# Optimization experiments

Measured on AMD Instinct MI355X. Metric: run time of the kernel, lower is better.

## Reference

```python
import jax
import jax.numpy as jnp
from jax import lax

D_MODEL = 1024
BATCH = 2
SEQ = 8192
DEPTH = 2
DEC_BATCH = 8
DEC_SEQ = 16
PAST_LEN = 4096

CHUNK = 64
LEFT_CHUNKS = 8
ATT_WINDOW = LEFT_CHUNKS * CHUNK
BAND = (LEFT_CHUNKS + 1) * CHUNK
N_HEADS_A = 8
HEAD_DIM_A = 64
WIDTH_A = N_HEADS_A * HEAD_DIM_A
REL_CLIP = 256
N_HEADS_B = 4
HEAD_DIM_B = 128
WIDTH_B = N_HEADS_B * HEAD_DIM_B
MIX_WIDTH = WIDTH_A + WIDTH_B
D_FF = 2816
CONV_W = 3
EPS = 1e-6
IN_SPLITS = (WIDTH_A, 2 * WIDTH_A, 3 * WIDTH_A,
             3 * WIDTH_A + WIDTH_B, 3 * WIDTH_A + 2 * WIDTH_B, 3 * WIDTH_A + 3 * WIDTH_B,
             3 * WIDTH_A + 4 * WIDTH_B, 3 * WIDTH_A + 4 * WIDTH_B + N_HEADS_B)
D_IN = 3 * WIDTH_A + 4 * WIDTH_B + 2 * N_HEADS_B


def rms_norm(x, g):
    xf = x.astype(jnp.float32)
    y = xf * lax.rsqrt(jnp.mean(xf * xf, axis=-1, keepdims=True) + EPS)
    return (y * g.astype(jnp.float32)).astype(x.dtype)


def rel_bias(rel_table, q_pos, k_pos):
    idx = jnp.clip(q_pos[:, None] - k_pos[None, :], -REL_CLIP, REL_CLIP) + REL_CLIP
    return rel_table[:, idx].astype(jnp.float32)


def band_attention_prompt(q, k, v, rel_table):
    B, S = q.shape[:2]
    n_chunks = S // CHUNK
    qc = q.reshape(B, n_chunks, CHUNK, N_HEADS_A, HEAD_DIM_A)
    pad = ((0, 0), (ATT_WINDOW, 0), (0, 0), (0, 0))
    kp = jnp.pad(k, pad).reshape(B, n_chunks + LEFT_CHUNKS, CHUNK, N_HEADS_A, HEAD_DIM_A)
    vp = jnp.pad(v, pad).reshape(B, n_chunks + LEFT_CHUNKS, CHUNK, N_HEADS_A, HEAD_DIM_A)
    band_idx = jnp.arange(n_chunks)[:, None] + jnp.arange(LEFT_CHUNKS + 1)[None, :]
    kb = kp[:, band_idx].reshape(B, n_chunks, BAND, N_HEADS_A, HEAD_DIM_A)
    vb = vp[:, band_idx].reshape(B, n_chunks, BAND, N_HEADS_A, HEAD_DIM_A)
    s = jnp.einsum('bcqhd,bckhd->bhcqk', qc, kb, preferred_element_type=jnp.float32)
    s = s * (HEAD_DIM_A ** -0.5)
    bias = rel_bias(rel_table, ATT_WINDOW + jnp.arange(CHUNK), jnp.arange(BAND))
    s = s + bias[None, :, None]
    valid = (jnp.arange(n_chunks)[:, None] + jnp.arange(BAND)[None, :] // CHUNK) >= LEFT_CHUNKS
    s = jnp.where(valid[None, None, :, None, :], s, -jnp.inf)
    p = jax.nn.softmax(s, axis=-1).astype(v.dtype)
    o = jnp.einsum('bhcqk,bckhd->bcqhd', p, vb)
    return o.reshape(B, S, WIDTH_A)


def band_attention_step(q, k, v, k_cache, v_cache, rel_table):
    B, S = q.shape[:2]
    L = k_cache.shape[2]
    kk = jnp.concatenate([k_cache.astype(k.dtype), k.transpose(0, 2, 1, 3)], axis=2)
    vv = jnp.concatenate([v_cache.astype(v.dtype), v.transpose(0, 2, 1, 3)], axis=2)
    s = jnp.einsum('bqhd,bhkd->bhqk', q, kk, preferred_element_type=jnp.float32)
    s = s * (HEAD_DIM_A ** -0.5) + rel_bias(rel_table, L + jnp.arange(S), jnp.arange(L + S))[None]
    p = jax.nn.softmax(s, axis=-1).astype(v.dtype)
    o = jnp.einsum('bhqk,bhkd->bqhd', p, vv)
    return o.reshape(B, S, WIDTH_A)


def mlstm_block(carry, inp):
    c_prev, n_prev, m_prev = carry
    q, k, v, ig, lf = inp
    L = q.shape[2]
    b = jnp.cumsum(lf, axis=-1)
    causal = jnp.tril(jnp.ones((L, L), dtype=bool))
    d_mat = b[..., :, None] - b[..., None, :] + ig[..., None, :]
    d_mat = jnp.where(causal, d_mat, -jnp.inf)
    inter = b + m_prev[..., None]
    m_t = jnp.maximum(inter, jnp.max(d_mat, axis=-1))
    w_intra = jnp.exp(d_mat - m_t[..., None])
    w_inter = jnp.exp(inter - m_t)
    qk = jnp.einsum('bhtd,bhsd->bhts', q, k) * w_intra
    num = jnp.einsum('bhts,bhse->bhte', qk, v) + w_inter[..., None] * jnp.einsum('bhtd,bhde->bhte', q, c_prev)
    den = jnp.sum(qk, axis=-1) + w_inter * jnp.einsum('bhtd,bhd->bht', q, n_prev)
    h = num / jnp.maximum(jnp.abs(den), jnp.exp(-m_t))[..., None]
    m_new = m_t[..., -1]
    w_s = jnp.exp(b[..., -1:] - b + ig - m_new[..., None])
    decay = jnp.exp(b[..., -1] + m_prev - m_new)
    c_new = decay[..., None, None] * c_prev + jnp.einsum('bhs,bhsd,bhse->bhde', w_s, k, v)
    n_new = decay[..., None] * n_prev + jnp.einsum('bhs,bhsd->bhd', w_s, k)
    return (c_new, n_new, m_new), h


def mlstm_sequence(q, k, v, ig, lf, c0, n0, m0):
    B, H, S, d = q.shape
    carry0 = (c0.astype(jnp.float32), n0.astype(jnp.float32), m0.astype(jnp.float32))
    if S <= CHUNK:
        carry, h = mlstm_block(carry0, (q, k, v, ig, lf))
        return h, carry
    nb = S // CHUNK

    def to_blocks(t):
        return jnp.moveaxis(t.reshape((B, H, nb, CHUNK) + t.shape[3:]), 2, 0)

    xs = (to_blocks(q), to_blocks(k), to_blocks(v), to_blocks(ig), to_blocks(lf))
    carry, hb = lax.scan(mlstm_block, carry0, xs)
    h = jnp.moveaxis(hb, 0, 2).reshape(B, H, S, d)
    return h, carry


def conv_ffn(h, buf, w_up, w_conv, b_conv, w_down):
    S = h.shape[1]
    u = h @ w_up
    ext = jnp.concatenate([buf.astype(u.dtype), u], axis=1)
    y = b_conv
    for j in range(CONV_W):
        y = y + ext[:, j:j + S] * w_conv[j]
    gate, up = jnp.split(y, 2, axis=-1)
    out = (jax.nn.gelu(gate, approximate=True) * up) @ w_down
    return out, ext[:, S:]


def layer(x, k_cache, v_cache, c0, n0, m0, conv_buf, norm_g, w_in, b_i, b_f, rel_table,
          g_att, g_mlstm, w_out, w_up, w_conv, b_conv, w_down):
    B, S, _ = x.shape
    h = rms_norm(x, norm_g[0])
    z = h @ w_in
    qa, ka, va, qb, kb, vb, ob, ib, fb = jnp.split(z, IN_SPLITS, axis=-1)
    qa = qa.reshape(B, S, N_HEADS_A, HEAD_DIM_A)
    ka = ka.reshape(B, S, N_HEADS_A, HEAD_DIM_A)
    va = va.reshape(B, S, N_HEADS_A, HEAD_DIM_A)
    if k_cache is None:
        att = band_attention_prompt(qa, ka, va, rel_table)
        keep = min(ATT_WINDOW, S)
        new_k = ka[:, S - keep:].transpose(0, 2, 1, 3)
        new_v = va[:, S - keep:].transpose(0, 2, 1, 3)
    else:
        att = band_attention_step(qa, ka, va, k_cache, v_cache, rel_table)
        new_k = ka.transpose(0, 2, 1, 3)
        new_v = va.transpose(0, 2, 1, 3)
    att = rms_norm(att, g_att)

    def heads_b(t):
        return t.reshape(B, S, N_HEADS_B, HEAD_DIM_B).transpose(0, 2, 1, 3).astype(jnp.float32)

    qh = heads_b(qb)
    kh = heads_b(kb) * (HEAD_DIM_B ** -0.5)
    vh = heads_b(vb)
    ig = (ib + b_i).astype(jnp.float32).transpose(0, 2, 1)
    lf = jax.nn.log_sigmoid((fb + b_f).astype(jnp.float32)).transpose(0, 2, 1)
    hb, (c1, n1, m1) = mlstm_sequence(qh, kh, vh, ig, lf, c0, n0, m0)
    hb = hb * lax.rsqrt(jnp.mean(hb * hb, axis=-1, keepdims=True) + EPS)
    hb = hb.transpose(0, 2, 1, 3).reshape(B, S, WIDTH_B)
    mlstm_out = (hb * g_mlstm.astype(jnp.float32) * jax.nn.sigmoid(ob.astype(jnp.float32))).astype(x.dtype)

    mix = jnp.concatenate([att, mlstm_out], axis=-1) @ w_out
    x = x + rms_norm(mix, norm_g[1])
    ffn, new_buf = conv_ffn(rms_norm(x, norm_g[2]), conv_buf, w_up, w_conv, b_conv, w_down)
    x = x + rms_norm(ffn, norm_g[3])
    return x, new_k, new_v, c1, n1, m1, new_buf


def setup_inputs(seed: int = 0) -> dict:
    key = jax.random.key(seed)
    ks = jax.random.split(key, 20)
    att_cache = min(ATT_WINDOW, PAST_LEN)
    f32 = jnp.float32
    nrm = lambda k, shape, s: (jax.random.normal(k, shape, f32) * s)
    return {
        "x_prompt": nrm(ks[0], (BATCH, SEQ, D_MODEL), 1.0),
        "x_sample": nrm(ks[1], (DEC_BATCH, DEC_SEQ, D_MODEL), 1.0),
        "cache_k_att": nrm(ks[2], (DEPTH, DEC_BATCH, N_HEADS_A, att_cache, HEAD_DIM_A), 1.0),
        "cache_v_att": nrm(ks[3], (DEPTH, DEC_BATCH, N_HEADS_A, att_cache, HEAD_DIM_A), 1.0),
        "state_mlstm_c": nrm(ks[4], (DEPTH, DEC_BATCH, N_HEADS_B, HEAD_DIM_B, HEAD_DIM_B), 0.1),
        "state_mlstm_n": nrm(ks[5], (DEPTH, DEC_BATCH, N_HEADS_B, HEAD_DIM_B), 0.1),
        "state_mlstm_m": nrm(ks[6], (DEPTH, DEC_BATCH, N_HEADS_B), 0.5),
        "cache_ffn_conv": nrm(ks[7], (DEPTH, DEC_BATCH, CONV_W - 1, 2 * D_FF), 1.0),
        "norm_g": 1.0 + nrm(ks[8], (DEPTH, 4, D_MODEL), 0.05),
        "w_in": nrm(ks[9], (DEPTH, D_MODEL, D_IN), D_MODEL ** -0.5),
        "b_i": nrm(ks[10], (DEPTH, N_HEADS_B), 0.1),
        "b_f": jnp.linspace(3.0, 6.0, N_HEADS_B, dtype=f32)[None, :] + nrm(ks[11], (DEPTH, N_HEADS_B), 0.1),
        "rel_table": nrm(ks[12], (DEPTH, N_HEADS_A, 2 * REL_CLIP + 1), 0.5),
        "g_att": 1.0 + nrm(ks[13], (DEPTH, WIDTH_A), 0.05),
        "g_mlstm": 1.0 + nrm(ks[14], (DEPTH, WIDTH_B), 0.05),
        "w_out": nrm(ks[15], (DEPTH, MIX_WIDTH, D_MODEL), MIX_WIDTH ** -0.5),
        "w_up": nrm(ks[16], (DEPTH, D_MODEL, 2 * D_FF), D_MODEL ** -0.5),
        "w_conv": nrm(ks[17], (DEPTH, CONV_W, 2 * D_FF), CONV_W ** -0.5),
        "b_conv": nrm(ks[18], (DEPTH, 2 * D_FF), 0.02),
        "w_down": nrm(ks[19], (DEPTH, D_FF, D_MODEL), D_FF ** -0.5),
    }


def reference(x_prompt, x_sample, cache_k_att, cache_v_att, state_mlstm_c, state_mlstm_n,
              state_mlstm_m, cache_ffn_conv, norm_g, w_in, b_i, b_f, rel_table, g_att, g_mlstm,
              w_out, w_up, w_conv, b_conv, w_down):
    bp = x_prompt.shape[0]
    c_zero = jnp.zeros((bp, N_HEADS_B, HEAD_DIM_B, HEAD_DIM_B), jnp.float32)
    n_zero = jnp.zeros((bp, N_HEADS_B, HEAD_DIM_B), jnp.float32)
    m_zero = jnp.zeros((bp, N_HEADS_B), jnp.float32)
    buf_zero = jnp.zeros((bp, CONV_W - 1, 2 * D_FF), x_prompt.dtype)
    xp = x_prompt
    xs = x_sample
    pk, pv, pc, pn, pm, pconv = [], [], [], [], [], []
    sk, sv, sc, sn, sm, sconv = [], [], [], [], [], []
    for l in range(DEPTH):
        xp, k1, v1, c1, n1, m1, b1 = layer(
            xp, None, None, c_zero, n_zero, m_zero, buf_zero, norm_g[l], w_in[l], b_i[l], b_f[l],
            rel_table[l], g_att[l], g_mlstm[l], w_out[l], w_up[l], w_conv[l], b_conv[l], w_down[l])
        pk.append(k1); pv.append(v1); pc.append(c1); pn.append(n1); pm.append(m1); pconv.append(b1)
        xs, k2, v2, c2, n2, m2, b2 = layer(
            xs, cache_k_att[l], cache_v_att[l], state_mlstm_c[l], state_mlstm_n[l], state_mlstm_m[l],
            cache_ffn_conv[l], norm_g[l], w_in[l], b_i[l], b_f[l], rel_table[l], g_att[l], g_mlstm[l],
            w_out[l], w_up[l], w_conv[l], b_conv[l], w_down[l])
        sk.append(k2); sv.append(v2); sc.append(c2); sn.append(n2); sm.append(m2); sconv.append(b2)
    k_att_prompt = jnp.stack(pk)
    v_att_prompt = jnp.stack(pv)
    mlstm_c_prompt = jnp.stack(pc)
    mlstm_n_prompt = jnp.stack(pn)
    mlstm_m_prompt = jnp.stack(pm)
    ffn_conv_prompt = jnp.stack(pconv)
    k_att_sample = jnp.stack(sk)
    v_att_sample = jnp.stack(sv)
    mlstm_c_sample = jnp.stack(sc)
    mlstm_n_sample = jnp.stack(sn)
# ... rest of the reference not shown
```

## Files before the change

kernel.hip:

```cpp
#include <hip/hip_runtime.h>
#include <hip/hip_cooperative_groups.h>
#include <cstdio>
#include <cstdint>
#include <cmath>
namespace cg = cooperative_groups;

namespace pg8 {
#define PG8_LAS __attribute__((address_space(3)))
typedef unsigned short bf16_t;
typedef short bf16x8 __attribute__((ext_vector_type(8)));
typedef float f32x4 __attribute__((ext_vector_type(4)));
typedef unsigned u32x4 __attribute__((ext_vector_type(4)));
constexpr int BM = 256, BK = 64, HALF = 128, HTB = HALF * BK * 2  , STAGE_BYTES = 8 * HTB, NXCD = 8, WGM = 8;

__host__ __device__ __forceinline__ int lds_byte(int r, int c) { const int st = (r >> 4) * 2 + (c >> 5), rr = r & 15, cc = c & 31, ob = rr * 64 + cc * 2; return st * 1024 + (ob ^ (((ob >> 9) & 1) << 5)); }
__host__ __device__ __forceinline__ void stage_rc(int b, int& R, int& C) { const int st = b / 1024, sb = b % 1024, swz = sb ^ (((sb >> 9) & 1) << 5); R = (st >> 1) * 16 + swz / 64; C = (st & 1) * 32 + (swz % 64) / 2; }
__host__ __device__ __forceinline__ int perm32(int rho) { const int n = rho >> 4, i = rho & 15; return 8 * (i >> 2) + 4 * n + (i & 3); }

struct Unit { int pm, pn; };
struct Gemm { const bf16_t* A; const bf16_t* Bt; int M, N, K; };

struct StaticOrder {
    int nM, nN, nwg, G, c;
    __host__ __device__ void init(int M, int N, int G_, int c_) { nM = M / BM; nN = N / BM; nwg = nM * nN; G = G_; c = c_; }
// ... 339 lines not shown
    for (int j = 0; j < 2; ++j) { xn[j] = (u32x4){0u, 0u, 0u, 0u}; fn[j] = xn[j]; xn2[j] = xn[j]; fn2[j] = xn[j]; }
    if (gw < MVALID) ROWS_LOAD(gw, vn, xn, fn);
    if (gw + NGW < MVALID) ROWS_LOAD(gw + NGW, vn2, xn2, fn2);
    for (int m = gw; m < MVALID; m += NGW) {
        float v[16], f[16];
#pragma unroll
        for (int j = 0; j < 2; ++j) {
            if (first) {
#pragma unroll
                for (int k = 0; k < 4; ++k) { v[8 * j + k] = vn[2 * j][k]; v[8 * j + 4 + k] = vn[2 * j + 1][k]; }
            } else { v[8 * j] = bflo(xn[j].x); v[8 * j + 1] = bfhi(xn[j].x); v[8 * j + 2] = bflo(xn[j].y); v[8 * j + 3] = bfhi(xn[j].y); v[8 * j + 4] = bflo(xn[j].z); v[8 * j + 5] = bfhi(xn[j].z); v[8 * j + 6] = bflo(xn[j].w); v[8 * j + 7] = bfhi(xn[j].w); }
            f[8 * j] = bflo(fn[j].x); f[8 * j + 1] = bfhi(fn[j].x); f[8 * j + 2] = bflo(fn[j].y); f[8 * j + 3] = bfhi(fn[j].y); f[8 * j + 4] = bflo(fn[j].z); f[8 * j + 5] = bfhi(fn[j].z); f[8 * j + 6] = bflo(fn[j].w); f[8 * j + 7] = bfhi(fn[j].w);
        }
#pragma unroll
        for (int j = 0; j < 4; ++j) vn[j] = vn2[j];
#pragma unroll
        for (int j = 0; j < 2; ++j) { xn[j] = xn2[j]; fn[j] = fn2[j]; }
        if (m + 2 * NGW < MVALID) ROWS_LOAD(m + 2 * NGW, vn2, xn2, fn2);
        if (addsrc) {
            float s = 0.f;
#pragma unroll
            for (int k = 0; k < 16; ++k) s += f[k] * f[k];
            const float r = 1.0f / sqrtf(wave_sum(s) * (1.f / DM) + EPS);
#pragma unroll
            for (int k = 0; k < 16; ++k) v[k] = v[k] + f[k] * r * ga[k];
#pragma unroll
            for (int j = 0; j < 2; ++j) {
                if (final) { float* yp = Y + (size_t)m * DM + 8 * lane + 512 * j; *(f32x4*)yp = (f32x4){v[8 * j], v[8 * j + 1], v[8 * j + 2], v[8 * j + 3]}; *(f32x4*)(yp + 4) = (f32x4){v[8 * j + 4], v[8 * j + 5], v[8 * j + 6], v[8 * j + 7]}; }
                else { u32x4 o; o.x = pk2(v[8 * j], v[8 * j + 1]); o.y = pk2(v[8 * j + 2], v[8 * j + 3]); o.z = pk2(v[8 * j + 4], v[8 * j + 5]); o.w = pk2(v[8 * j + 6], v[8 * j + 7]); *(u32x4*)(X16 + (size_t)m * DM + 8 * lane + 512 * j) = o; } }
        }
        if (gn) {
            float s = 0.f;
#pragma unroll
            for (int k = 0; k < 16; ++k) s += v[k] * v[k];
            const float r = 1.0f / sqrtf(wave_sum(s) * (1.f / DM) + EPS);
#pragma unroll
            for (int j = 0; j < 2; ++j) { u32x4 o;
                o.x = pk2(v[8 * j] * r * gb[8 * j], v[8 * j + 1] * r * gb[8 * j + 1]); o.y = pk2(v[8 * j + 2] * r * gb[8 * j + 2], v[8 * j + 3] * r * gb[8 * j + 3]);
                o.z = pk2(v[8 * j + 4] * r * gb[8 * j + 4], v[8 * j + 5] * r * gb[8 * j + 5]); o.w = pk2(v[8 * j + 6] * r * gb[8 * j + 6], v[8 * j + 7] * r * gb[8 * j + 7]);
                *(u32x4*)(ACT + (size_t)m * DM + 8 * lane + 512 * j) = o; }
        }
    }
#undef ROWS_LOAD
}

DI void mini_gemm(LAS unsigned char* lds, const bf16* A, const bf16* Bt, int K, bf16* O) {
    const int tid = get_tid(), lane = tid & 63, wave = tid >> 6, fr = lane & 15, fq = lane >> 4;
    LAS float* red = (LAS float*)lds;
    const int ksl = K >> 3, k0 = wave * ksl, nks = ksl >> 5;
    for (int unit = get_bid(); unit < 256; unit += get_nb()) {
        const int rt = unit >> 5, ct = unit & 31;
        const bf16* ap = A + (size_t)(rt * 16 + fr) * K + k0 + 8 * fq;
        const bf16* bp0 = Bt + (size_t)(ct * 32 + fr) * K + k0 + 8 * fq; const bf16* bp1 = bp0 + (size_t)16 * K;
        f32x4 acc0 = {0.f, 0.f, 0.f, 0.f}, acc1 = {0.f, 0.f, 0.f, 0.f};
#pragma unroll 4
        for (int ks = 0; ks < nks; ++ks) { const bf16x8 av = *(const bf16x8*)(ap + 32 * ks), b0 = *(const bf16x8*)(bp0 + 32 * ks), b1 = *(const bf16x8*)(bp1 + 32 * ks);
            acc0 = __builtin_amdgcn_mfma_f32_16x16x32_bf16(av, b0, acc0, 0, 0, 0); acc1 = __builtin_amdgcn_mfma_f32_16x16x32_bf16(av, b1, acc1, 0, 0, 0); }
#pragma unroll
        for (int j = 0; j < 4; ++j) { red[(wave * 2 + 0) * 256 + j * 64 + lane] = acc0[j]; red[(wave * 2 + 1) * 256 + j * 64 + lane] = acc1[j]; }
        __syncthreads();
        { const int n = tid >> 8, idx = tid & 255, j = idx >> 6, ln = idx & 63; float s = 0.f;
#pragma unroll
          for (int w = 0; w < 8; ++w) s += red[(w * 2 + n) * 256 + idx];
          O[(size_t)(rt * 16 + 4 * (ln >> 4) + j) * DM + ct * 32 + 16 * n + (ln & 15)] = (bf16)(pk2(s, 0.f) & 0xffffu); }
        __syncthreads();
    }
}

constexpr int VP = 144;
DI void attn_step(const bf16x8 (&kf)[4], const bf16x8 (&qf)[4], f32x16 (&O)[2], float& mrun, float& lrun, const LAS float* tab, float bias_far, bool nearb, int dq  , int maskfrom  ,
                  const LAS char* vs, int kb, int h, int q4, int p4, int blk) {
    bf16x8 vf0[2], vf1[2];
#pragma unroll
    for (int dt = 0; dt < 2; ++dt) {
        vf0[dt] = vtr2(vs + (kb + 4 * h + q4) * VP + 2 * (32 * dt + 16 * blk) + 8 * p4, 8 * VP);
        vf1[dt] = vtr2(vs + (kb + 16 + 4 * h + q4) * VP + 2 * (32 * dt + 16 * blk) + 8 * p4, 8 * VP); }
    f32x16 S = zero16();
#pragma unroll
    for (int s = 0; s < 4; ++s) S = MFMA32(kf[s], qf[s], S);
    if (nearb) {
#pragma unroll
        for (int i = 0; i < 16; ++i) { int d = dq - ((i & 3) + 8 * (i >> 2)); d = d > 256 ? 256 : d; S[i] += tab[d + 63]; }
    } else {
        const float bfar = tab[319];
#pragma unroll
        for (int i = 0; i < 16; ++i) S[i] += bfar;
    }
    if (maskfrom < 64) {
#pragma unroll
        for (int i = 0; i < 16; ++i) if ((i & 3) + 8 * (i >> 2) + 4 * h >= maskfrom) S[i] = -1e30f;
    }
    float mx = S[0];
#pragma unroll
    for (int i = 1; i < 16; ++i) mx = fmaxf(mx, S[i]);
    mx = fmaxf(mx, __shfl_xor(mx, 32));
    const float mnew = fmaxf(mrun, mx), alpha = __builtin_amdgcn_exp2f(mrun - mnew);
    float rs = 0.f;
#pragma unroll
    for (int i = 0; i < 16; ++i) { S[i] = __builtin_amdgcn_exp2f(S[i] - mnew); rs += S[i]; }
    lrun = lrun * alpha + rs;
    if (__builtin_amdgcn_ballot_w64(mnew > mrun)) { O[0] *= alpha; O[1] *= alpha; }
    mrun = mnew;
    const bf16x8 pf0 = pack8(S, 0), pf1 = pack8(S, 1);
#pragma unroll
    for (int dt = 0; dt < 2; ++dt) { O[dt] = MFMA32(vf0[dt], pf0, O[dt]); O[dt] = MFMA32(vf1[dt], pf1, O[dt]); }
}
template <bool SAMPLE>
DI void attn_unit(int l, int bb, int c, int qhalf, LAS unsigned char* lds) {
    const ArgsP a = get_args(); const int tid = get_tid(), lane = tid & 63, hd = tid >> 6, r = lane & 31, h = lane >> 5;
    const int i16 = lane & 15, q4 = i16 >> 2, p4 = i16 & 3, blk = (lane >> 4) & 1;
    const bf16* Z = (const bf16*)(a->ws + WS_Z); bf16* ACT = (bf16*)(a->ws + WS_ACT);
    LAS char* vs = (LAS char*)(lds + hd * 9216);
    const LAS float* tab = (const LAS float*)(lds + 73728 + hd * 1280);
    LAS float* xs = (LAS float*)(lds + 73728 + 10240);
    const int qrow0 = SAMPLE ? MPR + bb * 16 : bb * SEQ + c * 64;
    const bf16* kc16 = (const bf16*)(a->ws + WS_KC) + (size_t)(bb * 8 + hd) * 512 * 64;
    const bf16* vc16 = (const bf16*)(a->ws + WS_VC) + (size_t)(bb * 8 + hd) * 512 * 64;
    bf16x8 qf[4];
    { const int qr = SAMPLE ? (r < 16 ? r : 15) : 32 * qhalf + r;
#pragma unroll
      for (int s = 0; s < 4; ++s) qf[s] = *(const bf16x8*)(Z + (size_t)(qrow0 + qr) * NZ + hd * 64 + 16 * s + 8 * h); }
    f32x16 O[2]; O[0] = zero16(); O[1] = zero16(); float mrun = -1e30f, lrun = 0.f;
    const float bias_far = tab[319];
    const int q = 32 * qhalf + r;
    const int jstart = SAMPLE ? 0 : (c >= 8 ? 0 : 8 - c);
#define ATT_SRC(J) const bf16* kb_; const bf16* vb_; int pitch_, rmax_; \
    if (SAMPLE && (J) < 8) { kb_ = kc16 + (size_t)(64 * (J)) * 64; vb_ = vc16 + (size_t)(64 * (J)) * 64; pitch_ = 64; rmax_ = 63; } \
    else if (SAMPLE) { kb_ = Z + (size_t)qrow0 * NZ + 512 + hd * 64; vb_ = kb_ + 512; pitch_ = NZ; rmax_ = 15; } \
    else { kb_ = Z + (size_t)(bb * SEQ + (c + (J) - 8) * 64) * NZ + 512 + hd * 64; vb_ = kb_ + 512; pitch_ = NZ; rmax_ = 63; }
#define ATT_LOADK(J, KS, KF) do { ATT_SRC(J) int kr_ = 32 * (KS) + r; kr_ = kr_ > rmax_ ? rmax_ : kr_; (void)vb_; \
    _Pragma("unroll") for (int s = 0; s < 4; ++s) KF[s] = *(const bf16x8*)(kb_ + (size_t)kr_ * pitch_ + 16 * s + 8 * h); } while (0)
#define ATT_LOADV(J, VR) do { ATT_SRC(J) (void)kb_; \
    _Pragma("unroll") for (int it = 0; it < 8; ++it) { int key_ = it * 8 + (lane >> 3); key_ = key_ > rmax_ ? rmax_ : key_; VR[it] = *(const u32x4*)(vb_ + (size_t)key_ * pitch_ + (lane & 7) * 8); } } while (0)
    bf16x8 kA[4], kB[4]; u32x4 vr[8];
    ATT_LOADK(jstart, 0, kA);
    ATT_LOADV(jstart, vr);
#pragma unroll 1
    for (int j = jstart; j < 9; ++j) {
        LDS_FENCE();
#pragma unroll
        for (int it = 0; it < 8; ++it) *(LAS u32x4*)(vs + (it * 8 + (lane >> 3)) * VP + (lane & 7) * 16) = vr[it];
        if (j < 8) ATT_LOADV(j + 1, vr);
        ATT_LOADK(j, 1, kB);
        LDS_FENCE();
        const bool nearb = j >= 4; const int mf = (SAMPLE && j == 8) ? 16 : 64;
        attn_step(kA, qf, O, mrun, lrun, tab, bias_far, nearb, 512 + q - (64 * j + 4 * h), mf, vs, 0, h, q4, p4, blk);
        if (j < 8) ATT_LOADK(j + 1, 0, kA);
        if (!(SAMPLE && j == 8)) attn_step(kB, qf, O, mrun, lrun, tab, bias_far, nearb, 512 + q - (64 * j + 32 + 4 * h), 64, vs, 32, h, q4, p4, blk);
    }
#undef ATT_SRC
#undef ATT_LOADK
#undef ATT_LOADV
    const float lt = lrun + __shfl_xor(lrun, 32); const float inv = 1.0f / lt; float ssq = 0.f;
#pragma unroll
    for (int dt = 0; dt < 2; ++dt) { O[dt] *= inv;
#pragma unroll
        for (int i = 0; i < 16; ++i) ssq += O[dt][i] * O[dt][i]; }
    ssq += __shfl_xor(ssq, 32);
    if (h == 0) xs[hd * 64 + 32 * qhalf + r] = ssq;
    __syncthreads();
    const float* gatt = a->in[13] + l * 512 + hd * 64;
    float tot = 0.f;
#pragma unroll
    for (int w = 0; w < 8; ++w) tot += xs[w * 64 + 32 * qhalf + r];
    const float rr = 1.0f / sqrtf(tot * (1.f / 512.f) + EPS);
    const bool ok = SAMPLE ? (r < 16) : true;
    bf16* orow = ACT + (size_t)(qrow0 + 32 * qhalf + r) * DM + hd * 64;
    if (ok) {
#pragma unroll
// ... 210 lines not shown
        for (int et = 0; et < 4; ++et)
#pragma unroll
            for (int g = 0; g < 4; ++g) ogv[et][g] = *(const u32x2*)(Z + (size_t)rowt * NZ + 3072 + head * 128 + 32 * et + 8 * g + 4 * h);
        for (int st = 0; st <= tt; ++st) {
            f32x16 S = zero16();
            const int kr = 32 * st + r; const int krow = row0 + (sample ? (kr < 16 ? kr : 15) : kr);
            if (st == 0) {
#pragma unroll
                for (int s = 0; s < 8; ++s) S = MFMA32(kf0[s], qf[s], S);
            } else {
#pragma unroll
                for (int s = 0; s < 8; ++s) { const bf16x8 kf = *(const bf16x8*)(Z + (size_t)krow * NZ + 2048 + head * 128 + 16 * s + 8 * h); S = MFMA32(kf, qf[s], S); }
            }
#pragma unroll
            for (int i = 0; i < 16; ++i) { const int sl = 32 * st + (i & 3) + 8 * (i >> 2) + 4 * h; const float wgt = (sl <= t) ? __expf(bt + AS[sl] - mtt) : 0.f; S[i] *= wgt; denp += S[i]; }
            const bf16x8 pf0 = pack8(S, 0), pf1 = pack8(S, 1);
#pragma unroll
            for (int et = 0; et < 4; ++et) {
                const bf16x8 v0 = vtr2(vbase + (32 * st + 4 * h + q4) * MPB + 2 * (32 * et + 16 * blk) + 8 * p4, 8 * MPB);
                const bf16x8 v1 = vtr2(vbase + (32 * st + 16 + 4 * h + q4) * MPB + 2 * (32 * et + 16 * blk) + 8 * p4, 8 * MPB);
                acc[et] = MFMA32(v0, pf0, acc[et]); acc[et] = MFMA32(v1, pf1, acc[et]);
            }
        }
        den += denp + __shfl_xor(denp, 32);
        const float dd = fmaxf(fabsf(den), __expf(-mtt)); const float inv = 1.0f / dd;
        float ssq = 0.f;
#pragma unroll
        for (int et = 0; et < 4; ++et) { acc[et] *= inv;
#pragma unroll
            for (int i = 0; i < 16; ++i) ssq += acc[et][i] * acc[et][i]; }
        ssq += __shfl_xor(ssq, 32);
        const float rr = 1.0f / sqrtf(ssq * (1.f / 128.f) + EPS);
        const bool ok = sample ? (t < 16) : true;
        if (ok) {
            const float* gml = a->in[14] + l * 512 + head * 128;
#pragma unroll
            for (int et = 0; et < 4; ++et)
#pragma unroll
                for (int g = 0; g < 4; ++g) { const int e0 = 32 * et + 8 * g + 4 * h;
                    const u32x2 ob = ogv[et][g]; const f32x4 gm = *(const f32x4*)(gml + e0);
                    const float o0 = bflo(ob.x), o1 = bfhi(ob.x), o2 = bflo(ob.y), o3 = bfhi(ob.y);
                    const float y0 = acc[et][4 * g] * rr * gm.x * __builtin_amdgcn_rcpf(1.f + __expf(-o0)), y1 = acc[et][4 * g + 1] * rr * gm.y * __builtin_amdgcn_rcpf(1.f + __expf(-o1));
                    const float y2 = acc[et][4 * g + 2] * rr * gm.z * __builtin_amdgcn_rcpf(1.f + __expf(-o2)), y3 = acc[et][4 * g + 3] * rr * gm.w * __builtin_amdgcn_rcpf(1.f + __expf(-o3));
                    u32x2 o; o.x = pk2(y0, y1); o.y = pk2(y2, y3);
                    *(u32x2*)(ACT + (size_t)rowt * DM + 512 + head * 128 + e0) = o; }
        }
    }
    __syncthreads();
}
DI void sample_m2(int l, int sb, int hp, LAS unsigned char* lds) {
    const ArgsP a = get_args(); const int tid = get_tid();
    bf16* SC = (bf16*)(a->ws + WS_SC); const float* BL = (const float*)(a->ws + WS_BL); const float* AC = (const float*)(a->ws + WS_AC);
    float* MPREV = (float*)(a->ws + WS_MPREV); const float* NC = (const float*)(a->ws + WS_NC); float* NPREV = (float*)(a->ws + WS_NPREV);
    LAS float* Lc = (LAS float*)lds; LAS float* Ls = Lc + 128 * 129;
    for (int hh = 2 * hp; hh < 2 * hp + 2; ++hh) {
        const int su = sb * 4 + hh, u = 1024 + su;
        const float* c0p = a->in[4] + (size_t)(l * 32 + su) * 16384; bf16* scp = SC + (size_t)u * 16384; float* ocp = a->out + O_CS + (size_t)(l * 32 + su) * 16384;
        const float m0 = a->in[6][l * 32 + su];
        const float bl = BL[u], ac = AC[u]; const float mn = bl + fmaxf(m0, ac); const float dec = expf(bl + m0 - mn), sc = expf(bl + ac - mn);
#pragma unroll 1
        for (int i0 = 0; i0 < 32; i0 += 16) {
            float cv[16]; unsigned short sv[16];
#pragma unroll
            for (int ii = 0; ii < 16; ++ii) { const int idx = tid + (i0 + ii) * NTHR; cv[ii] = c0p[idx]; sv[ii] = scp[idx]; }
#pragma unroll
            for (int ii = 0; ii < 16; ++ii) { const int idx = tid + (i0 + ii) * NTHR; const int r = idx >> 7, q = idx & 127; Lc[r * 129 + q] = cv[ii]; Ls[r * 129 + q] = bf2f(sv[ii]); }
        }
        __syncthreads();
#pragma unroll
        for (int ii = 0; ii < 32; ++ii) { const int idx = tid + ii * NTHR; const int r = idx >> 7, q = idx & 127;
            scp[idx] = (bf16)(pk2(Lc[q * 129 + r], 0.f) & 0xffffu);
            ocp[idx] = dec * Lc[r * 129 + q] + sc * Ls[q * 129 + r]; }
        if (tid < 128) { const float n0 = a->in[5][(size_t)(l * 32 + su) * 128 + tid]; NPREV[(size_t)u * 128 + tid] = n0; a->out[O_NS + (size_t)(l * 32 + su) * 128 + tid] = dec * n0 + sc * NC[(size_t)u * 128 + tid]; }
        if (tid == 0) { MPREV[u] = m0; a->out[O_MS + l * 32 + su] = mn; }
        __syncthreads();
    }
}
#define BLOCK_MEM_SYNC() do { asm volatile("s_waitcnt vmcnt(0)" ::: "memory"); __syncthreads(); __builtin_amdgcn_fence(__ATOMIC_ACQUIRE, "agent"); asm volatile("s_waitcnt vmcnt(0)" ::: "memory"); } while (0)
DI void load_bias(int l, LAS unsigned char* lds) {
    const ArgsP a = get_args(); const int tid = get_tid();
    for (int e = tid; e < 8 * 320; e += NTHR) { const int hd = e / 320, i = e % 320; ((LAS float*)(lds + 73728))[hd * 320 + i] = a->in[12][(size_t)(l * 8 + hd) * 513 + 193 + i] * 1.4426950408889634f; }
    __syncthreads();
}
DI void phase_ce(int l, bool isE, LAS unsigned char* lds) {
    if (!isE) phase_c_pre(l);
    const int bid = get_bid(), nb = get_nb();
    const bool deal = (nb == 256);
    const int v = deal ? ((bid & 7) * 32 + (bid >> 3)) : bid;
    if (!isE) {
        for (int t = v; t < 16; t += nb) {
            m1_item(true, t >> 1, 0, lds, t & 1);
            BLOCK_MEM_SYNC();
            sample_m2(l, t >> 1, t & 1, lds);
            BLOCK_MEM_SYNC();
            m3_item(l, true, t >> 1, 0, lds, t & 1);
        }
    }
    int q_lo, q_hi, q_st, m_lo = 256, m_hi = 256, m_st = 1;
    if (deal) {
        if (isE) { q_lo = v; q_hi = v + 1; q_st = 1; }
        else { const int w = v - 16; q_lo = w < 0 ? 264 : (w * 264) / 240; q_hi = w < 0 ? 264 : ((w + 1) * 264) / 240; q_st = 1;
               const int r1 = 2 * w - q_lo; const bool one = (w >= 0) && (q_hi - q_lo == 1); if (one) { m_lo = (r1 * 256) / 216; m_hi = ((r1 + 1) * 256) / 216; } }
    } else { q_lo = isE ? 520 : bid; q_hi = 520; q_st = nb; if (!isE) { m_lo = bid; m_hi = 256; m_st = nb; } }
    if (q_lo < q_hi) load_bias(l, lds);
    const int npr = (deal && !isE) ? 256 : 512;
    for (int q = q_lo; q < q_hi && q < npr; q += q_st) { const int g = (deal && isE) ? 256 + q : q; attn_unit<false>(l, g >> 8, (g >> 1) & 127, g & 1, lds); }
    { int q0 = q_lo; if (q0 < npr) q0 += ((npr - q0 + q_st - 1) / q_st) * q_st;
      for (int q = q0; q < q_hi; q += q_st) attn_unit<true>(l, q - npr, 0, 0, lds); }
    __syncthreads();
    for (int t = m_lo; t < m_hi; t += m_st) m1_item(false, t >> 7, t & 127, lds);
    if (isE) for (int it = bid; it < 256; it += nb) m3_item(l, false, it >> 7, it & 127, lds);
}

DI float gelu_tanh(float x) { const float ee = __builtin_amdgcn_exp2f(x * (2.3022082f + 0.10294324f * x * x)); return x - x * __builtin_amdgcn_rcpf(ee + 1.f); }
DI void ld8(const bf16* p, float (&o)[8]) { const u32x4 x = *(const u32x4*)p; o[0] = bflo(x.x); o[1] = bfhi(x.x); o[2] = bflo(x.y); o[3] = bfhi(x.y); o[4] = bflo(x.z); o[5] = bfhi(x.z); o[6] = bflo(x.w); o[7] = bfhi(x.w); }
DI void ldf8(const float* p, float (&o)[8]) { const f32x4 x = *(const f32x4*)p, y = *(const f32x4*)(p + 4); o[0] = x.x; o[1] = x.y; o[2] = x.z; o[3] = x.w; o[4] = y.x; o[5] = y.y; o[6] = y.z; o[7] = y.w; }
DI void phase_fix(int l) {
    const ArgsP a = get_args(); const int gt = get_bid() * NTHR + get_tid(), NTH = get_nb() * NTHR;
    const bf16* UQ = (const bf16*)(a->ws + WS_UQ); bf16* G = (bf16*)(a->ws + WS_G);
    const float* wc = a->in[17] + (size_t)l * 3 * NU; const float* bc = a->in[18] + (size_t)l * NU;
    for (int item = gt; item < (MVALID / 16) * 352; item += NTH) {
        const int k = item / 352, cc = item % 352, j0 = cc * 8; const int m0 = 16 * k;
        const bool smp = m0 >= MPR; const bool bstart = smp ? true : ((m0 & (SEQ - 1)) == 0); const int sb = smp ? (m0 - MPR) >> 4 : 0;
        float w0g[8], w1g[8], w2g[8], bg[8], w0u[8], w1u[8], w2u[8], bu[8];
        ldf8(wc + j0, w0g); ldf8(wc + NU + j0, w1g); ldf8(wc + 2 * NU + j0, w2g); ldf8(bc + j0, bg);
        ldf8(wc + DFF + j0, w0u); ldf8(wc + NU + DFF + j0, w1u); ldf8(wc + 2 * NU + DFF + j0, w2u); ldf8(bc + DFF + j0, bu);
        float p2g[8], p1g[8], p2u[8], p1u[8], c0g[8], c0u[8], c1g[8], c1u[8];
        if (bstart) {
            if (smp) { const float* cb = a->in[7] + (size_t)((l * 8 + sb) * 2) * NU; ldf8(cb + j0, p2g); ldf8(cb + NU + j0, p1g); ldf8(cb + DFF + j0, p2u); ldf8(cb + NU + DFF + j0, p1u); }
            else {
#pragma unroll
                for (int q = 0; q < 8; ++q) { p2g[q] = 0.f; p1g[q] = 0.f; p2u[q] = 0.f; p1u[q] = 0.f; } }
        } else { const bf16* pq = UQ + (size_t)(4 * (k - 1) + 2) * NU; ld8(pq + j0, p2g); ld8(pq + NU + j0, p1g); ld8(pq + DFF + j0, p2u); ld8(pq + NU + DFF + j0, p1u); }
        const bf16* cq = UQ + (size_t)(4 * k) * NU; ld8(cq + j0, c0g); ld8(cq + DFF + j0, c0u); ld8(cq + NU + j0, c1g); ld8(cq + NU + DFF + j0, c1u);
        float o0[8], o1[8];
#pragma unroll
        for (int q = 0; q < 8; ++q) {
            o0[q] = gelu_tanh(bg[q] + p2g[q] * w0g[q] + p1g[q] * w1g[q] + c0g[q] * w2g[q]) * (bu[q] + p2u[q] * w0u[q] + p1u[q] * w1u[q] + c0u[q] * w2u[q]);
            o1[q] = gelu_tanh(bg[q] + p1g[q] * w0g[q] + c0g[q] * w1g[q] + c1g[q] * w2g[q]) * (bu[q] + p1u[q] * w0u[q] + c0u[q] * w1u[q] + c1u[q] * w2u[q]); }
        u32x4 ov; ov.x = pk2(o0[0], o0[1]); ov.y = pk2(o0[2], o0[3]); ov.z = pk2(o0[4], o0[5]); ov.w = pk2(o0[6], o0[7]);
        *(u32x4*)(G + (size_t)m0 * DFF + j0) = ov;
        ov.x = pk2(o1[0], o1[1]); ov.y = pk2(o1[2], o1[3]); ov.z = pk2(o1[4], o1[5]); ov.w = pk2(o1[6], o1[7]);
        *(u32x4*)(G + (size_t)(m0 + 1) * DFF + j0) = ov;
        const bool lastg = smp ? true : ((m0 & (SEQ - 1)) == SEQ - 16);
        if (lastg) {
            float* fo = smp ? a->out + O_FS + (size_t)((l * 8 + sb) * 2) * NU : a->out + O_FP + (size_t)((l * 2 + (m0 >> 13)) * 2) * NU;
            float e0[8], e1[8]; const bf16* lq = UQ + (size_t)(4 * k + 2) * NU;
            ld8(lq + j0, e0); ld8(lq + NU + j0, e1);
            *(f32x4*)(fo + j0) = (f32x4){e0[0], e0[1], e0[2], e0[3]}; *(f32x4*)(fo + j0 + 4) = (f32x4){e0[4], e0[5], e0[6], e0[7]};
            *(f32x4*)(fo + NU + j0) = (f32x4){e1[0], e1[1], e1[2], e1[3]}; *(f32x4*)(fo + NU + j0 + 4) = (f32x4){e1[4], e1[5], e1[6], e1[7]};
            ld8(lq + DFF + j0, e0); ld8(lq + NU + DFF + j0, e1);
            *(f32x4*)(fo + DFF + j0) = (f32x4){e0[0], e0[1], e0[2], e0[3]}; *(f32x4*)(fo + DFF + j0 + 4) = (f32x4){e0[4], e0[5], e0[6], e0[7]};
            *(f32x4*)(fo + NU + DFF + j0) = (f32x4){e1[0], e1[1], e1[2], e1[3]}; *(f32x4*)(fo + NU + DFF + j0 + 4) = (f32x4){e1[4], e1[5], e1[6], e1[7]};
        }
    }
}

#define XB_TMO      128
#define XB_XCNT(j)  (256  + 64 * (j))
#define XB_XSUB(j)  (1280 + 64 * (j))
#define XB_XGEN(j)  (2304 + 64 * (j))
#define XB_TOP      3328
#define XB_TOPGEN   3392
#define XCD_BAR_WORDS 3456
#define XB_SPIN_CAP (1u << 18)
__device__ __forceinline__ unsigned xb_ld(unsigned* p)              { return __hip_atomic_load(p, __ATOMIC_RELAXED, __HIP_MEMORY_SCOPE_AGENT); }
__device__ __forceinline__ unsigned xb_add(unsigned* p, unsigned v) { return __hip_atomic_fetch_add(p, v, __ATOMIC_RELAXED, __HIP_MEMORY_SCOPE_AGENT); }
__device__ __forceinline__ unsigned xb_xcc_id() { return (unsigned)__builtin_amdgcn_s_getreg((3 << 11) | 20) & 0xFu; }
#define XB_SPIN(cond, bar) do { unsigned _sp = 0; while (cond) { __builtin_amdgcn_s_sleep(1); \
    if ((++_sp & 255u) == 0u) { if (xb_ld(&(bar)[XB_TMO])) break; if (_sp > XB_SPIN_CAP) { atomicAdd(&(bar)[XB_TMO], 1u); break; } } } } while (0)

struct XcdBarrier {
    unsigned* bar; unsigned x;
    volatile LAS unsigned* st;
};

__device__ __forceinline__ XcdBarrier xcd_barrier_post(unsigned* bar, volatile LAS unsigned* st) {
    XcdBarrier b; b.bar = bar; b.x = xb_xcc_id(); b.st = st;
    if (threadIdx.x == 0) (void)xb_add(&bar[XB_XCNT(b.x)], 1u);
    return b;
}
__device__ __forceinline__ void xcd_barrier_complete(unsigned* bar, unsigned x, unsigned& nloc, unsigned& nx) {
    const unsigned G = gridDim.x * gridDim.y * gridDim.z;
    unsigned sum, cnt, mine, sp = 0u;
    for (;;) {
        sum = 0u; cnt = 0u; mine = 0u;
#pragma unroll
        for (unsigned j = 0; j < 16; ++j) { const unsigned c = xb_ld(&bar[XB_XCNT(j)]); sum += c; cnt += (c > 0u) ? 1u : 0u; mine = (j == x) ? c : mine; }
        if (sum == G) break;
        __builtin_amdgcn_s_sleep(1);
        if ((++sp & 255u) == 0u) { if (xb_ld(&bar[XB_TMO])) break; if (sp > XB_SPIN_CAP) { atomicAdd(&bar[XB_TMO], 1u); break; } }
    }
    nloc = mine > 0u ? mine : 1u; nx = cnt > 0u ? cnt : 1u;
}
// ... 5 lines not shown
        unsigned* bar = b.bar;
        __builtin_amdgcn_s_waitcnt(0);
        unsigned nloc = b.st[0], nx = b.st[1];
        if (nloc == 0u) { xcd_barrier_complete(bar, b.x, nloc, nx); b.st[0] = nloc; b.st[1] = nx; }
        const unsigned old = xb_add(&bar[XB_XSUB(b.x)], 1u);
        const unsigned gen = old / nloc;
        if (old + 1u == (gen + 1u) * nloc) {
            __builtin_amdgcn_fence(__ATOMIC_RELEASE, "agent");
            asm volatile("s_waitcnt vmcnt(0)" ::: "memory");
            const unsigned og = xb_add(&bar[XB_TOP], 1u);
            const unsigned tg = og / nx;
            if (og + 1u == (tg + 1u) * nx) xb_add(&bar[XB_TOPGEN], 1u);
            else XB_SPIN(xb_ld(&bar[XB_TOPGEN]) == tg, bar);
            __builtin_amdgcn_fence(__ATOMIC_ACQUIRE, "agent");
            xb_add(&bar[XB_XGEN(b.x)], 1u);
            asm volatile("s_waitcnt vmcnt(0)" ::: "memory");
        } else {
            XB_SPIN(xb_ld(&bar[XB_XGEN(b.x)]) == gen, bar);
            __builtin_amdgcn_fence(__ATOMIC_ACQUIRE, "agent");
            asm volatile("s_waitcnt vmcnt(0)" ::: "memory");
        }
    }
    __syncthreads();
}


#ifndef PHMASK
#define PHMASK 0xffff
#endif
#ifndef REP_GEMM
#define REP_GEMM 1
#endif
#ifndef REP_C
#define REP_C 1
#endif
#ifndef REP_E
#define REP_E 1
#endif
#ifndef REP_SYNC
#define REP_SYNC 1
#endif
#ifndef REP_CONV
#define REP_CONV 1
#endif
__global__ void __launch_bounds__(NTHR, 2) fwd_mega(Args a_unused) {
    extern __shared__ __attribute__((aligned(16))) unsigned char lds_raw[];
    LAS unsigned char* lds0 = (LAS unsigned char*)lds_raw;
    cg::grid_group grid = cg::this_grid();
    volatile LAS unsigned* st = (volatile LAS unsigned*)(lds0 + 147456);
    if (threadIdx.x < 4) st[threadIdx.x] = 0u;
    __syncthreads();
    unsigned* barw = (unsigned*)(get_args()->ws + WS_BAR);
    if (blockIdx.x == 0) { for (int i = threadIdx.x; i < XCD_BAR_WORDS; i += NTHR) __hip_atomic_store(barw + i, 0u, __ATOMIC_RELAXED, __HIP_MEMORY_SCOPE_AGENT); }
    grid.sync();
    const XcdBarrier bar = xcd_barrier_post(barw, st);
#pragma nounroll
    for (int step = 0; step < 21; ++step) {
        const int l = step / 10, ph = (step == 20) ? 12 : step % 10;
        LAS unsigned char* lds = lds0; asm volatile("" : "+s"(lds));
        if (ph == 1 || ph == 5 || ph == 7 || ph == 9) {
            if (PHMASK & 4) {
            const ArgsP a = get_args(); unsigned char* ws = a->ws;
            const bf16* A; const bf16* Bt; void* O; int M, N, K, mode;
            if (ph == 1)       { A = (const bf16*)(ws + WS_ACT); Bt = (const bf16*)(ws + WS_WIN); O = ws + WS_Z; M = MPAD; N = NZ + 256; K = DM; mode = 1; }
            else if (ph == 5)  { A = (const bf16*)(ws + WS_ACT); Bt = (const bf16*)(ws + WS_WOUT); O = ws + WS_MIX; M = MPR; N = DM; K = DM; mode = 0; }
            else if (ph == 7)  { A = (const bf16*)(ws + WS_ACT); Bt = (const bf16*)(ws + WS_WUP); O = ws + WS_G; M = MPAD; N = NU; K = DM; mode = 3; }
            else               { A = (const bf16*)(ws + WS_G); Bt = (const bf16*)(ws + WS_WDN); O = ws + WS_FFN; M = MPR; N = DM; K = DFF; mode = 0; }
            pg8::EpiGen E{O, N, mode, ws + WS_UQ, a->in[17] + (size_t)l * 3 * NU, a->in[18] + (size_t)l * NU, (float*)(ws + WS_IG), (float*)(ws + WS_LF), a->in[10] + l * 4, a->in[11] + l * 4};
            pg8::Gemm g{A, Bt, M, N, K}; pg8::StaticOrder S; S.init(M, N, get_nb(), get_bid());
            pg8::gemm_phase<pg8::EpiGen, pg8::StaticOrder, true, true>(lds, g, S, E);
            if (ph == 5 || ph == 9) mini_gemm(lds, A + (size_t)MPR * K, Bt, K, (bf16*)O + (size_t)MPR * DM);
            }
        } else if (ph == 0 || ph == 6 || ph == 12) {
            if (ph == 0 && (PHMASK & 1)) { phase_convert(l, lds); __syncthreads(); }
            if (PHMASK & 2) {
            const ArgsP a = get_args();
            const float* ngl = a->in[8] + (size_t)l * 4 * DM;
            bool first; const bf16* addsrc; const float* gadd; const float* gn; int gl;
            if (ph == 0) { first = (l == 0); addsrc = (l == 0) ? nullptr : (const bf16*)(a->ws + WS_FFN); gadd = ngl - DM; gn = ngl; gl = -1; }
            else if (ph == 6) { first = (l == 0); addsrc = (const bf16*)(a->ws + WS_MIX); gadd = ngl + DM; gn = ngl + 2 * DM; gl = -1; }
            else { first = false; addsrc = (const bf16*)(a->ws + WS_FFN); gadd = a->in[8] + (size_t)7 * DM; gn = nullptr; gl = -1; }
            phase_rows(lds, first, addsrc, gadd, gn, gl, ph == 12);
            }
        } else if (ph == 2 || ph == 4) { if (PHMASK & 8) phase_ce(l, ph == 4, lds); }
        else if (ph == 3) { if (PHMASK & 16) phase_m2(l, lds); }
        else { if (PHMASK & 512) phase_fix(l); }
        if (step < 20) xcd_barrier(bar);
    }
}

extern "C" void kernel_launch(void* const* d_in, const int* in_sizes, int n_in, void* d_out, int out_size, void* d_ws, size_t ws_size, hipStream_t stream) {
    static int grid = 0;
    if (grid == 0) {
        if (n_in != 20 || (size_t)out_size != O_END || ws_size < WS_END) { fprintf(stderr, "kernel_launch: unexpected shapes: n_in %d out %d ws %zu\n", n_in, out_size, ws_size); grid = -1; return; }
        int dev = 0, cus = 0, per_cu = 0;
        (void)hipGetDevice(&dev);
        (void)hipDeviceGetAttribute(&cus, hipDeviceAttributeMultiprocessorCount, dev);
        (void)hipFuncSetAttribute((const void*)fwd_mega, hipFuncAttributeMaxDynamicSharedMemorySize, LDS_BYTES);
        (void)hipOccupancyMaxActiveBlocksPerMultiprocessor(&per_cu, (const void*)fwd_mega, NTHR, LDS_BYTES);
        if (per_cu < 1) per_cu = 1;
        grid = cus * per_cu;
    }
    if (grid < 0) return;
    Args a{};
    for (int i = 0; i < 20; ++i) a.in[i] = (const float*)d_in[i];
    a.out = (float*)d_out; a.ws = (unsigned char*)d_ws;
    void* args[] = {&a};
    hipError_t e = hipLaunchCooperativeKernel((const void*)fwd_mega, dim3(grid), dim3(NTHR), args, LDS_BYTES, stream);
    if (e != hipSuccess) fprintf(stderr, "cooperative launch failed: %s (grid %d)\n", hipGetErrorString(e), grid);
}
```

Before: 1.463 ms.

## Move all attention units into phase C and slim phase E to mLSTM output

All 520 attention work units, including the 256 prompt units previously deferred to phase E, now run in phase C, dealt across the 240 non-sample blocks alongside a rebalanced share of mLSTM m1 items. Phase E is left with only the m3 mLSTM output items. The far-band bias now comes from the passed-in bias_far argument rather than an LDS table lookup. The goal is better load balance between the two phases around the grid barrier, at the cost of a longer phase C and a changed overlap with phase_m2.

New measurement: 1.455 ms. No clear change (-0.5%).

```diff
diff --git a/kernel.hip b/kernel.hip
--- a/kernel.hip
+++ b/kernel.hip
@@ -445,9 +445,8 @@
 #pragma unroll
         for (int i = 0; i < 16; ++i) { int d = dq - ((i & 3) + 8 * (i >> 2)); d = d > 256 ? 256 : d; S[i] += tab[d + 63]; }
     } else {
-        const float bfar = tab[319];
-#pragma unroll
-        for (int i = 0; i < 16; ++i) S[i] += bfar;
+#pragma unroll
+        for (int i = 0; i < 16; ++i) S[i] += bias_far;
     }
     if (maskfrom < 64) {
 #pragma unroll
@@ -824,34 +823,32 @@
     for (int e = tid; e < 8 * 320; e += NTHR) { const int hd = e / 320, i = e % 320; ((LAS float*)(lds + 73728))[hd * 320 + i] = a->in[12][(size_t)(l * 8 + hd) * 513 + 193 + i] * 1.4426950408889634f; }
     __syncthreads();
 }
-DI void phase_ce(int l, bool isE, LAS unsigned char* lds) {
-    if (!isE) phase_c_pre(l);
+DI void phase_c(int l, LAS unsigned char* lds) {
+    phase_c_pre(l);
     const int bid = get_bid(), nb = get_nb();
     const bool deal = (nb == 256);
     const int v = deal ? ((bid & 7) * 32 + (bid >> 3)) : bid;
-    if (!isE) {
-        for (int t = v; t < 16; t += nb) {
-            m1_item(true, t >> 1, 0, lds, t & 1);
-            BLOCK_MEM_SYNC();
-            sample_m2(l, t >> 1, t & 1, lds);
-            BLOCK_MEM_SYNC();
-            m3_item(l, true, t >> 1, 0, lds, t & 1);
-        }
-    }
-    int q_lo, q_hi, q_st, m_lo = 256, m_hi = 256, m_st = 1;
-    if (deal) {
-        if (isE) { q_lo = v; q_hi = v + 1; q_st = 1; }
-        else { const int w = v - 16; q_lo = w < 0 ? 264 : (w * 264) / 240; q_hi = w < 0 ? 264 : ((w + 1) * 264) / 240; q_st = 1;
-               const int r1 = 2 * w - q_lo; const bool one = (w >= 0) && (q_hi - q_lo == 1); if (one) { m_lo = (r1 * 256) / 216; m_hi = ((r1 + 1) * 256) / 216; } }
-    } else { q_lo = isE ? 520 : bid; q_hi = 520; q_st = nb; if (!isE) { m_lo = bid; m_hi = 256; m_st = nb; } }
-    if (q_lo < q_hi) load_bias(l, lds);
-    const int npr = (deal && !isE) ? 256 : 512;
-    for (int q = q_lo; q < q_hi && q < npr; q += q_st) { const int g = (deal && isE) ? 256 + q : q; attn_unit<false>(l, g >> 8, (g >> 1) & 127, g & 1, lds); }
-    { int q0 = q_lo; if (q0 < npr) q0 += ((npr - q0 + q_st - 1) / q_st) * q_st;
-      for (int q = q0; q < q_hi; q += q_st) attn_unit<true>(l, q - npr, 0, 0, lds); }
+    for (int t = v; t < 16; t += nb) {
+        m1_item(true, t >> 1, 0, lds, t & 1);
+        BLOCK_MEM_SYNC();
+        sample_m2(l, t >> 1, t & 1, lds);
+        BLOCK_MEM_SYNC();
+        m3_item(l, true, t >> 1, 0, lds, t & 1);
+    }
+    int p_lo, p_hi, p_st, m_lo, m_hi, m_st;
+    if (deal) { const int w = v - 16; p_lo = w < 0 ? 520 : (w * 520) / 240; p_hi = w < 0 ? 520 : ((w + 1) * 520) / 240; p_st = 1;
+                const int r2 = 3 * w - p_lo; const bool two = (w >= 0) && (p_hi - p_lo == 2); m_lo = two ? (r2 * 256) / 200 : 256; m_hi = two ? ((r2 + 1) * 256) / 200 : 256; m_st = 1; }
+    else { p_lo = bid; p_hi = 520; p_st = nb; m_lo = bid; m_hi = 256; m_st = nb; }
+    if (p_lo < p_hi) load_bias(l, lds);
+    for (int p = p_lo; p < p_hi; p += p_st) {
+        if (p >= 512) attn_unit<true>(l, p - 512, 0, 0, lds);
+        else attn_unit<false>(l, p >> 8, (p >> 1) & 127, p & 1, lds);
+    }
     __syncthreads();
     for (int t = m_lo; t < m_hi; t += m_st) m1_item(false, t >> 7, t & 127, lds);
-    if (isE) for (int it = bid; it < 256; it += nb) m3_item(l, false, it >> 7, it & 127, lds);
+}
+DI void phase_e(int l, LAS unsigned char* lds) {
+    for (int it = get_bid(); it < 256; it += get_nb()) m3_item(l, false, it >> 7, it & 127, lds);
 }
 
 DI float gelu_tanh(float x) { const float ee = __builtin_amdgcn_exp2f(x * (2.3022082f + 0.10294324f * x * x)); return x - x * __builtin_amdgcn_rcpf(ee + 1.f); }
@@ -1023,8 +1020,9 @@
             else { first = false; addsrc = (const bf16*)(a->ws + WS_FFN); gadd = a->in[8] + (size_t)7 * DM; gn = nullptr; gl = -1; }
             phase_rows(lds, first, addsrc, gadd, gn, gl, ph == 12);
             }
-        } else if (ph == 2 || ph == 4) { if (PHMASK & 8) phase_ce(l, ph == 4, lds); }
+        } else if (ph == 2) { if (PHMASK & 8) phase_c(l, lds); }
         else if (ph == 3) { if (PHMASK & 16) phase_m2(l, lds); }
+        else if (ph == 4) { if (PHMASK & 32) phase_e(l, lds); }
         else { if (PHMASK & 512) phase_fix(l); }
         if (step < 20) xcd_barrier(bar);
     }
```
